# Kernel tuning notes

Hardware: AMD Instinct MI355X
Metric: run time of the kernel (lower is better)

## Reference

```python
"""Hybrid 4-layer causal decoder trunk (YOCO-style dual path).

Layers 0..N_A-1 (self path): sandwich-normed token-mixing sub-layer whose single
combined input projection feeds a multi-scale causal pooling mixer (PoolFormer
style, windows 2/4/8/16) and a 4-head memory cross-attention; then a sandwich-normed
SwiGLU FFN. After the last self-path layer the residual stream is normed once and
projected to ONE shared K/V (rotary on K) for all three dilation head groups.
Layers N_A..DEPTH-1 (cross path): same sub-layer layout, but the main mixer is
LongNet-style dilated sliding-window attention with head groups (128,1),(512,4),
(2048,16) reading the shared K/V; group outputs are weighted by their softmax
denominators.

Inputs:  x (BATCH, SEQ, D_MODEL) f32, mem (BATCH, N_MEM, D_MODEL) f32,
         positions (BATCH, SEQ) int32, plus weights.
Output:  (BATCH, SEQ, D_MODEL).
"""
import jax, jax.numpy as jnp
from jax import lax

D_MODEL = 1024
BATCH = 16
SEQ = 2048
DEPTH = 4

N_MEM = 256
HEAD_DIM = 64
N_MEM_HEADS = 4
MEM_W = N_MEM_HEADS * HEAD_DIM
MAIN_W = D_MODEL - MEM_W
MIX_W = MAIN_W + MEM_W
POOL_WINDOWS = (2, 4, 8, 16)
POOL_GROUP = MAIN_W // len(POOL_WINDOWS)
DIL_PATTERNS = ((128, 1), (512, 4), (2048, 16))
N_GROUPS = len(DIL_PATTERNS)
HEADS_PER_GROUP = MAIN_W // (N_GROUPS * HEAD_DIM)
N_DIL_HEADS = N_GROUPS * HEADS_PER_GROUP
N_A_LAYERS = DEPTH // 2
D_FF = ((8 * D_MODEL + 3 * 256 - 1) // (3 * 256)) * 256
ROPE_THETA = 10000.0
EPS = 1e-6
NEG = -1e30


def rms_norm(x, g):
    xf = x.astype(jnp.float32)
    y = xf * lax.rsqrt(jnp.mean(xf * xf, axis=-1, keepdims=True) + EPS)
    return (y * g.astype(jnp.float32)).astype(x.dtype)


def rope(t, positions):
    half = HEAD_DIM // 2
    freqs = ROPE_THETA ** (-jnp.arange(half, dtype=jnp.float32) / half)
    ang = positions.astype(jnp.float32)[..., None] * freqs
    cos = jnp.cos(ang)[:, :, None, :]
    sin = jnp.sin(ang)[:, :, None, :]
    tf = t.astype(jnp.float32)
    t1, t2 = tf[..., :half], tf[..., half:]
    return jnp.concatenate([t1 * cos - t2 * sin, t1 * sin + t2 * cos], axis=-1).astype(t.dtype)


def pool_mixer(u, w_pool, scale):
    S = u.shape[1]
    uf = u.astype(jnp.float32)
    c = jnp.cumsum(uf, axis=1)
    t = jnp.arange(S)
    outs = []
    for gi, w in enumerate(POOL_WINDOWS):
        sl = slice(gi * POOL_GROUP, (gi + 1) * POOL_GROUP)
        cg = c[..., sl]
        shifted = jnp.pad(cg, ((0, 0), (w, 0), (0, 0)))[:, :S]
        cnt = jnp.minimum(t + 1, w).astype(jnp.float32)[None, :, None]
        outs.append((cg - shifted) / cnt - uf[..., sl])
    p = jnp.stack(outs, axis=2).astype(u.dtype)
    y = jnp.einsum('bsgc,gce->bsge', p, w_pool).reshape(u.shape)
    return y * scale


def to_strided(t, d):
    B, S = t.shape[:2]
    return t.reshape((B, S // d, d) + t.shape[2:]).swapaxes(1, 2)


def kv_blocks(t, d, steps):
    s = to_strided(t, d)
    B, _, L, H, hd = s.shape
    nb = -(-L // steps)
    Lp = nb * steps
    s = jnp.pad(s, ((0, 0), (0, 0), (steps, Lp - L), (0, 0), (0, 0)))
    s = s.reshape(B, d, nb + 1, steps, H, hd)
    return jnp.concatenate([s[:, :, :-1], s[:, :, 1:]], axis=3)


def band_mask(nb, steps):
    i = jnp.arange(steps)[:, None] + steps
    j = jnp.arange(2 * steps)[None, :]
    rel = i - j
    m = (rel >= 0) & (rel <= steps)
    n = jnp.arange(nb)[:, None, None]
    return m[None] & ((n > 0) | (j >= steps)[None])


def dilated_group_attn(q, kk, vv, d, steps):
    B, S, H, hd = q.shape
    L = S // d
    nb = kk.shape[2]
    Lp = nb * steps
    qs = jnp.pad(to_strided(q, d), ((0, 0), (0, 0), (0, Lp - L), (0, 0), (0, 0)))
    qs = qs.reshape(B, d, nb, steps, H, hd)
    s = jnp.einsum('bdnqhe,bdnkhe->bdnhqk', qs, kk).astype(jnp.float32) * (HEAD_DIM ** -0.5)
    s = jnp.where(band_mask(nb, steps)[None, None, :, None], s, NEG)
    lse = jax.nn.logsumexp(s, axis=-1)
    p = jnp.exp(s - lse[..., None]).astype(vv.dtype)
    o = jnp.einsum('bdnhqk,bdnkhe->bdnqhe', p, vv)
    o = o.reshape(B, d, Lp, H, hd)[:, :, :L].swapaxes(1, 2).reshape(B, S, H, hd)
    lse = lse.transpose(0, 1, 2, 4, 3).reshape(B, d, Lp, H)[:, :, :L].swapaxes(1, 2).reshape(B, S, H)
    return o, lse


def build_shared_kv(x, positions, kv_norm, w_kv):
    B, S, _ = x.shape
    kv = rms_norm(x, kv_norm) @ w_kv
    k = rope(kv[..., :MAIN_W].reshape(B, S, N_DIL_HEADS, HEAD_DIM), positions)
    v = kv[..., MAIN_W:].reshape(B, S, N_DIL_HEADS, HEAD_DIM)
    k = k.reshape(B, S, N_GROUPS, HEADS_PER_GROUP, HEAD_DIM)
    v = v.reshape(B, S, N_GROUPS, HEADS_PER_GROUP, HEAD_DIM)
    shared = []
    for g, (win, d) in enumerate(DIL_PATTERNS):
        steps = win // d
        shared.append((kv_blocks(k[:, :, g], d, steps), kv_blocks(v[:, :, g], d, steps)))
    return shared


def dilated_mixer(zq, positions, shared):
    B, S, _ = zq.shape
    q = rope(zq.reshape(B, S, N_DIL_HEADS, HEAD_DIM), positions)
    q = q.reshape(B, S, N_GROUPS, HEADS_PER_GROUP, HEAD_DIM)
    outs, lses = [], []
    for g, (win, d) in enumerate(DIL_PATTERNS):
        kk, vv = shared[g]
        o, l = dilated_group_attn(q[:, :, g], kk, vv, d, win // d)
        outs.append(o)
        lses.append(l)
    o = jnp.stack(outs, axis=2)
    alpha = jax.nn.softmax(jnp.stack(lses, axis=2), axis=2)
    return (o * alpha[..., None].astype(o.dtype)).reshape(B, S, MAIN_W)


def memory_attn(zm, mem, g, w_mkv):
    B, S, _ = zm.shape
    M = mem.shape[1]
    q = zm.reshape(B, S, N_MEM_HEADS, HEAD_DIM)
    kv = rms_norm(mem, g) @ w_mkv
    km = kv[..., :MEM_W].reshape(B, M, N_MEM_HEADS, HEAD_DIM)
    vm = kv[..., MEM_W:].reshape(B, M, N_MEM_HEADS, HEAD_DIM)
    s = jnp.einsum('bshe,bmhe->bhsm', q, km).astype(jnp.float32) * (HEAD_DIM ** -0.5)
    p = jax.nn.softmax(s, axis=-1).astype(vm.dtype)
    return jnp.einsum('bhsm,bmhe->bshe', p, vm).reshape(B, S, MEM_W)


def setup_inputs(seed: int = 0) -> dict:
    key = jax.random.key(seed)
    ks = jax.random.split(key, 14)
    f32 = jnp.float32
    nrm = lambda k, shape, fan: jax.random.normal(k, shape, f32) * (fan ** -0.5)
    return {
        "x": jax.random.normal(ks[0], (BATCH, SEQ, D_MODEL), f32),
        "mem": jax.random.normal(ks[1], (BATCH, N_MEM, D_MODEL), f32),
        "positions": jnp.broadcast_to(jnp.arange(SEQ, dtype=jnp.int32)[None], (BATCH, SEQ)),
        "norm_gains": 1.0 + 0.05 * jax.random.normal(ks[2], (DEPTH, 4, D_MODEL), f32),
        "mem_norm": 1.0 + 0.05 * jax.random.normal(ks[3], (DEPTH, D_MODEL), f32),
        "w_in": nrm(ks[4], (DEPTH, D_MODEL, MIX_W), D_MODEL),
        "w_mem_kv": nrm(ks[5], (DEPTH, D_MODEL, 2 * MEM_W), D_MODEL),
        "w_out": nrm(ks[6], (DEPTH, MIX_W, D_MODEL), MIX_W),
        "w_pool": nrm(ks[7], (N_A_LAYERS, len(POOL_WINDOWS), POOL_GROUP, POOL_GROUP), POOL_GROUP),
        "pool_scale": 1.0 + 0.1 * jax.random.normal(ks[8], (N_A_LAYERS, MAIN_W), f32),
        "kv_norm": 1.0 + 0.05 * jax.random.normal(ks[9], (D_MODEL,), f32),
        "w_kv": nrm(ks[10], (D_MODEL, 2 * MAIN_W), D_MODEL),
        "w_gate_up": nrm(ks[11], (DEPTH, D_MODEL, 2 * D_FF), D_MODEL),
        "w_down": nrm(ks[12], (DEPTH, D_FF, D_MODEL), D_FF),
    }


def reference(x, mem, positions, norm_gains, mem_norm, w_in, w_mem_kv, w_out,
              w_pool, pool_scale, kv_norm, w_kv, w_gate_up, w_down):
    shared = None
    for l in range(DEPTH):
        h = rms_norm(x, norm_gains[l, 0])
        z = h @ w_in[l]
        z_main, z_mem = z[..., :MAIN_W], z[..., MAIN_W:]
        if l < N_A_LAYERS:
            y_main = pool_mixer(z_main, w_pool[l], pool_scale[l])
        else:
            y_main = dilated_mixer(z_main, positions, shared)
        y_mem = memory_attn(z_mem, mem, mem_norm[l], w_mem_kv[l])
        y = jnp.concatenate([y_main, y_mem], axis=-1) @ w_out[l]
        x = x + rms_norm(y, norm_gains[l, 1])
        h = rms_norm(x, norm_gains[l, 2])
        gu = h @ w_gate_up[l]
        y = (jax.nn.silu(gu[..., :D_FF]) * gu[..., D_FF:]) @ w_down[l]
        x = x + rms_norm(y, norm_gains[l, 3])
        if l == N_A_LAYERS - 1:
            shared = build_shared_kv(x, positions, kv_norm, w_kv)
    return x
```

## Files before the change

### kernel.hip

```cpp
#include <hip/hip_runtime.h>
#include <hip/hip_cooperative_groups.h>
#include <cstdio>
#include <cstdint>
namespace cg = cooperative_groups;
namespace pg8 {
#define PG8_LAS __attribute__((address_space(3)))
typedef unsigned short bf16_t;
typedef short bf16x8 __attribute__((ext_vector_type(8)));
typedef float f32x4 __attribute__((ext_vector_type(4)));
typedef unsigned u32x4 __attribute__((ext_vector_type(4)));
constexpr int BM = 256, BK = 64, HALF = 128, HTB = HALF * BK * 2  , STAGE_BYTES = 8 * HTB, NXCD = 8, WGM = 8;

__host__ __device__ __forceinline__ int lds_byte(int r, int c) { const int st = (r >> 4) * 2 + (c >> 5), rr = r & 15, cc = c & 31, ob = rr * 64 + cc * 2; return st * 1024 + (ob ^ (((ob >> 9) & 1) << 5)); }
__host__ __device__ __forceinline__ void stage_rc(int b, int& R, int& C) { const int st = b / 1024, sb = b % 1024, swz = sb ^ (((sb >> 9) & 1) << 5); R = (st >> 1) * 16 + swz / 64; C = (st & 1) * 32 + (swz % 64) / 2; }
__host__ __device__ __forceinline__ int perm32(int rho) { const int n = rho >> 4, i = rho & 15; return 8 * (i >> 2) + 4 * n + (i & 3); }

struct Unit { int pm, pn; };
struct Gemm { const bf16_t* A; const bf16_t* Bt; int M, N, K; };

struct StaticOrder {
    int nM, nN, nwg, G, c;
    __host__ __device__ void init(int M, int N, int G_, int c_) { nM = M / BM; nN = N / BM; nwg = nM * nN; G = G_; c = c_; }
    __host__ __device__ bool next(int i, Unit& u) const {
        const long L = (long)i * G + c; if (L >= nwg) return false;
        int wgid = (int)L; { const int q = nwg / NXCD, r = nwg % NXCD, xcd = wgid % NXCD, off = wgid / NXCD; wgid = (xcd < r ? xcd * (q + 1) : r * (q + 1) + (xcd - r) * q) + off; }
        const int nig = WGM * nN, gid = wgid / nig, fm = gid * WGM, gsz = (nM - fm) < WGM ? (nM - fm) : WGM;
        u.pm = fm + ((wgid % nig) % gsz); u.pn = (wgid % nig) / gsz; return true;
    }
    __device__ __forceinline__ void a_ready(const Unit&) const {}
    __device__ __forceinline__ void done(const Unit&) const {}
};

__device__ __forceinline__ unsigned cvt_pk_bf16(float lo, float hi) { unsigned r; asm volatile("v_cvt_pk_bf16_f32 %0, %1, %2" : "=v"(r) : "v"(lo), "v"(hi)); return r; }
constexpr float C2 = 0.125f * 1.4426950408889634f;
struct EpiAll {
    static constexpr bool PERM = true, AFTER_DRAIN = false;
    int kind; bf16_t* o0; bf16_t* o1; const float* rs; const float* rope;
    __device__ __forceinline__ void operator()(const f32x4 (&acc)[2][2][4][2], const Unit& u, int wr, int wc, int fr, int fq) const {
        const int row0 = u.pm * BM + wr * 64 + fr;
        if (kind <= 2) {
            bf16_t* base; int ldc, colt; bool rp = false; float sc = 1.f;
            if (kind == 0) { base = o0; ldc = 1024; colt = u.pn * 256; if (u.pn == 3) sc = C2; }
            else if (kind == 1) { if (u.pn < 4) { base = o0; ldc = 1024; colt = u.pn * 256; rp = u.pn < 3; sc = C2; } else { base = o1; ldc = 1536; colt = u.pn * 256 - 1024; rp = u.pn < 7; } }
            else { base = o0 + (size_t)(u.pn >> 1) * 4096 * 512; ldc = 512; colt = (u.pn & 1) * 256; }
#pragma unroll
            for (int ai = 0; ai < 2; ++ai)
#pragma unroll
                for (int m = 0; m < 4; ++m) { const int r = row0 + ai * HALF + m * 16; const float rsv = rs[r] * sc;
#pragma unroll
                    for (int bj = 0; bj < 2; ++bj) { const int c = colt + bj * HALF + wc * 32 + fq * 8;
                        f32x4 v0 = acc[ai][bj][m][0] * rsv, v1 = acc[ai][bj][m][1] * rsv;
                        if (rp) { const int j = (c & 63) >> 3; const f32x4 cs = *(const f32x4*)(rope + (size_t)r * 64 + 4 * j), sn = *(const f32x4*)(rope + (size_t)r * 64 + 32 + 4 * j);
                            const f32x4 a = v0 * cs - v1 * sn, b = v0 * sn + v1 * cs; v0 = a; v1 = b; }
                        u32x4 w; w.x = cvt_pk_bf16(v0[0], v0[1]); w.y = cvt_pk_bf16(v0[2], v0[3]); w.z = cvt_pk_bf16(v1[0], v1[1]); w.w = cvt_pk_bf16(v1[2], v1[3]);
                        *(u32x4*)(base + (size_t)r * ldc + c) = w; } }
        } else if (kind == 3) {
#pragma unroll
            for (int ai = 0; ai < 2; ++ai)
#pragma unroll
                for (int m = 0; m < 4; ++m) { const int r = row0 + ai * HALF + m * 16;
#pragma unroll
                    for (int bj = 0; bj < 2; ++bj) { const int c = u.pn * 256 + bj * HALF + wc * 32 + fq * 8;
                        const f32x4 v0 = acc[ai][bj][m][0], v1 = acc[ai][bj][m][1];
                        u32x4 w; w.x = cvt_pk_bf16(v0[0], v0[1]); w.y = cvt_pk_bf16(v0[2], v0[3]); w.z = cvt_pk_bf16(v1[0], v1[1]); w.w = cvt_pk_bf16(v1[2], v1[3]);
                        *(u32x4*)(o0 + (size_t)r * 1024 + c) = w; } }
        } else {
            typedef unsigned u32x2 __attribute__((ext_vector_type(2)));
#pragma unroll
            for (int ai = 0; ai < 2; ++ai)
#pragma unroll
                for (int m = 0; m < 4; ++m) { const int r = row0 + ai * HALF + m * 16; const float rsv = rs[r];
#pragma unroll
                    for (int bj = 0; bj < 2; ++bj) { const int c = u.pn * 128 + bj * 64 + wc * 16 + fq * 4;
                        const f32x4 g = acc[ai][bj][m][0] * rsv, up = acc[ai][bj][m][1] * rsv; f32x4 h;
#pragma unroll
                        for (int t = 0; t < 4; ++t) h[t] = g[t] * __builtin_amdgcn_rcpf(1.f + __builtin_amdgcn_exp2f(-1.4426950408889634f * g[t])) * up[t];
                        u32x2 w; w.x = cvt_pk_bf16(h[0], h[1]); w.y = cvt_pk_bf16(h[2], h[3]);
                        *(u32x2*)(o0 + (size_t)r * 2816 + c) = w; } }
        }
    }
};

template <int KC, class Epi, class Sched, bool ALIGN_EPI = false, bool SP2 = false>
__device__ __forceinline__ void gemm_phase(PG8_LAS unsigned char* lds, const Gemm g, const Sched& S, const Epi& E) {
    int tid_ = threadIdx.x; asm volatile("" : "+v"(tid_));
    const int tid = tid_, wid = __builtin_amdgcn_readfirstlane(tid >> 6), lane = tid & 63, wr = wid >> 2, wc = wid & 3, fr = lane & 15, fq = lane >> 4;
    constexpr int K = KC, nt = K / BK;
    unsigned voffA[2], voffB[2];
#pragma unroll
    for (int i = 0; i < 2; ++i) { int R, C; stage_rc(tid * 16 + i * 8192, R, C); const int Rb = Epi::PERM ? ((R & ~31) + perm32(R & 31)) : R;
        voffA[i] = (unsigned)(R * K + C) * 2u; voffB[i] = (unsigned)(Rb * K + C) * 2u; }
    const size_t kstep = (size_t)(BK * 2);
    const size_t hstep = (size_t)HALF * K * 2;
    const size_t tstep = 2 * hstep;
    const unsigned ldsw = (unsigned)wid * 1024u;
    const int aoff = lds_byte(wr * 64 + fr, fq * 8), boff = lds_byte(wc * 32 + fr, fq * 8);
#define PG8_SA(b, h) (((b) * 2 + (h)) * HTB)
#define PG8_SB(b, h) ((4 + (b) * 2 + (h)) * HTB)
#define PG8_STAGE(bufoff, gbase, voff) do { _Pragma("unroll") for (int _i = 0; _i < 2; ++_i) \
        __builtin_amdgcn_global_load_lds((const unsigned*)((const char*)(gbase) + (voff)[_i]), (PG8_LAS unsigned*)(lds + (bufoff) + ldsw + _i * 8192), 16, 0, 0); } while (0)
#define PG8_LDA(dst, b, h) do { _Pragma("unroll") for (int m = 0; m < 4; ++m) _Pragma("unroll") for (int k = 0; k < 2; ++k) dst[m][k] = *(const PG8_LAS bf16x8*)(lds + PG8_SA(b, h) + aoff + m * 2048 + k * 1024); } while (0)
#define PG8_LDB(dst, b, h) do { _Pragma("unroll") for (int n = 0; n < 2; ++n) _Pragma("unroll") for (int k = 0; k < 2; ++k) dst[n][k] = *(const PG8_LAS bf16x8*)(lds + PG8_SB(b, h) + boff + n * 2048 + k * 1024); } while (0)
#define PG8_MMA(ai, bj, At, Bt) do { __builtin_amdgcn_s_setprio(1); _Pragma("unroll") for (int m = 0; m < 4; ++m) _Pragma("unroll") for (int n = 0; n < 2; ++n) _Pragma("unroll") for (int k = 0; k < 2; ++k) \
        acc[ai][bj][m][n] = __builtin_amdgcn_mfma_f32_16x16x32_bf16(Bt[n][k], At[m][k], acc[ai][bj][m][n], 0, 0, 0); __builtin_amdgcn_s_setprio(0); } while (0)
#define PG8_WAIT_V(n) asm volatile("s_waitcnt vmcnt(" #n ")" ::: "memory")
#define PG8_WAIT_L(n) asm volatile("s_waitcnt lgkmcnt(" #n ")" ::: "memory")
#define PG8_BAR __builtin_amdgcn_s_barrier()
#define PG8_SCHED __builtin_amdgcn_sched_barrier(0)
    Unit cur, nxt; int ui = 0;
    if (!S.next(0, cur)) return;
    f32x4 acc[2][2][4][2];
#pragma unroll
    for (int a = 0; a < 2; ++a)
#pragma unroll
        for (int b = 0; b < 2; ++b)
#pragma unroll
            for (int m = 0; m < 4; ++m)
#pragma unroll
                for (int n = 0; n < 2; ++n) acc[a][b][m][n] = (f32x4){0.f, 0.f, 0.f, 0.f};
    bf16x8 At[4][2], B0[2][2], B1[2][2];
    const char* cA = (const char*)g.A + (size_t)cur.pm * tstep; const char* cB = (const char*)g.Bt + (size_t)cur.pn * tstep;
    S.a_ready(cur);
    if constexpr (SP2) {
        PG8_STAGE(PG8_SB(0, 0), cB, voffB); PG8_STAGE(PG8_SB(0, 1), cB + hstep, voffB); PG8_STAGE(PG8_SA(0, 0), cA, voffA); PG8_STAGE(PG8_SA(0, 1), cA + hstep, voffA);
        if (wr == 1) PG8_BAR;
        PG8_WAIT_V(2); PG8_BAR;
        PG8_STAGE(PG8_SB(1, 0), cB + kstep, voffB); PG8_STAGE(PG8_SA(1, 0), cA + kstep, voffA); PG8_STAGE(PG8_SB(1, 1), cB + hstep + kstep, voffB);
        PG8_WAIT_V(6); PG8_BAR;
    } else {
        PG8_STAGE(PG8_SB(0, 0), cB, voffB); PG8_STAGE(PG8_SA(0, 0), cA, voffA); PG8_STAGE(PG8_SB(0, 1), cB + hstep, voffB); PG8_STAGE(PG8_SA(0, 1), cA + hstep, voffA);
        if (wr == 1) PG8_BAR;
        PG8_WAIT_V(4); PG8_BAR;
        PG8_STAGE(PG8_SB(1, 0), cB + kstep, voffB); PG8_STAGE(PG8_SA(1, 0), cA + kstep, voffA); PG8_STAGE(PG8_SB(1, 1), cB + hstep + kstep, voffB);
        PG8_WAIT_V(6); PG8_BAR;
    }
    for (;;) {
        const bool has_next = S.next(ui + 1, nxt);
        const char* nA = has_next ? (const char*)g.A + (size_t)nxt.pm * tstep : cA; const char* nB = has_next ? (const char*)g.Bt + (size_t)nxt.pn * tstep : cB;
        for (int t = 0; t < nt; t += 2) {
            const bool last = (t == nt - 2);
            const char* a1 = cA + (size_t)(t + 1) * kstep;
            const char* a2 = last ? nA : cA + (size_t)(t + 2) * kstep; const char* b2 = last ? nB : cB + (size_t)(t + 2) * kstep;
            const char* a3 = a2 + kstep; const char* b3 = b2 + kstep;
            if (last && has_next) S.a_ready(nxt);
            if constexpr (SP2) {
            PG8_LDB(B0, 0, 0); PG8_LDB(B1, 0, 1); PG8_SCHED; PG8_LDA(At, 0, 0); PG8_STAGE(PG8_SA(1, 1), a1 + hstep, voffA);
            PG8_WAIT_V(8); PG8_WAIT_L(0); PG8_BAR; PG8_MMA(0, 0, At, B0); PG8_MMA(0, 1, At, B1); PG8_BAR; PG8_SCHED;
            PG8_LDA(At, 0, 1); PG8_STAGE(PG8_SB(0, 0), b2, voffB); PG8_STAGE(PG8_SB(0, 1), b2 + hstep, voffB); PG8_STAGE(PG8_SA(0, 0), a2, voffA);
            PG8_WAIT_V(8); PG8_WAIT_L(0); PG8_BAR; PG8_MMA(1, 0, At, B0); PG8_MMA(1, 1, At, B1); PG8_BAR; PG8_SCHED;
            PG8_LDB(B0, 1, 0); PG8_LDB(B1, 1, 1); PG8_SCHED; PG8_LDA(At, 1, 0); PG8_STAGE(PG8_SA(0, 1), a2 + hstep, voffA);
            PG8_WAIT_V(8); PG8_WAIT_L(0); PG8_BAR; PG8_MMA(0, 0, At, B0); PG8_MMA(0, 1, At, B1); PG8_BAR; PG8_SCHED;
            PG8_LDA(At, 1, 1); PG8_STAGE(PG8_SB(1, 0), b3, voffB); PG8_STAGE(PG8_SB(1, 1), b3 + hstep, voffB); PG8_STAGE(PG8_SA(1, 0), a3, voffA);
            PG8_WAIT_V(8); PG8_WAIT_L(0); PG8_BAR; PG8_MMA(1, 0, At, B0); PG8_MMA(1, 1, At, B1); PG8_BAR; PG8_SCHED;
            } else {
            PG8_LDB(B0, 0, 0); PG8_SCHED; PG8_LDA(At, 0, 0); PG8_STAGE(PG8_SA(1, 1), a1 + hstep, voffA);
            PG8_WAIT_L(8); PG8_BAR; PG8_WAIT_L(0); PG8_MMA(0, 0, At, B0); PG8_BAR; PG8_SCHED;
            PG8_LDB(B1, 0, 1); PG8_STAGE(PG8_SB(0, 0), b2, voffB);
            PG8_BAR; PG8_WAIT_L(0); PG8_MMA(0, 1, At, B1); PG8_BAR;
            PG8_LDA(At, 0, 1); PG8_STAGE(PG8_SA(0, 0), a2, voffA);
            PG8_BAR; PG8_WAIT_L(0); PG8_MMA(1, 0, At, B0); PG8_BAR; PG8_SCHED;
            PG8_STAGE(PG8_SB(0, 1), b2 + hstep, voffB);
            PG8_WAIT_V(6); PG8_BAR; PG8_MMA(1, 1, At, B1); PG8_BAR;
            PG8_LDB(B0, 1, 0); PG8_SCHED; PG8_LDA(At, 1, 0); PG8_STAGE(PG8_SA(0, 1), a2 + hstep, voffA);
            PG8_WAIT_L(8); PG8_BAR; PG8_WAIT_L(0); PG8_MMA(0, 0, At, B0); PG8_BAR; PG8_SCHED;
            PG8_LDB(B1, 1, 1); PG8_STAGE(PG8_SB(1, 0), b3, voffB);
            PG8_BAR; PG8_WAIT_L(0); PG8_MMA(0, 1, At, B1); PG8_BAR;
            PG8_LDA(At, 1, 1); PG8_STAGE(PG8_SA(1, 0), a3, voffA);
            PG8_BAR; PG8_WAIT_L(0); PG8_MMA(1, 0, At, B0); PG8_BAR; PG8_SCHED;
            PG8_STAGE(PG8_SB(1, 1), b3 + hstep, voffB);
            PG8_WAIT_V(6); PG8_BAR; PG8_MMA(1, 1, At, B1); PG8_BAR;
            }
        }
        if constexpr (ALIGN_EPI) { if (wr == 0) PG8_BAR; }
        if constexpr (!Epi::AFTER_DRAIN) { E(acc, cur, wr, wc, fr, fq); S.done(cur); }
        if (!has_next) break;
#pragma unroll
        for (int a = 0; a < 2; ++a)
#pragma unroll
            for (int b = 0; b < 2; ++b)
#pragma unroll
                for (int m = 0; m < 4; ++m)
#pragma unroll
                    for (int n = 0; n < 2; ++n) acc[a][b][m][n] = (f32x4){0.f, 0.f, 0.f, 0.f};
        cur = nxt; cA = nA; cB = nB; ++ui;
        if constexpr (ALIGN_EPI) { if (wr == 1) PG8_BAR; }
    }
    PG8_WAIT_V(0);
    if constexpr (!ALIGN_EPI) { if (wr == 0) PG8_BAR; }
    PG8_BAR;
    if constexpr (Epi::AFTER_DRAIN) { E.fused(acc, cur, wr, wc, fr, fq, lds, wid, lane); S.done(cur); }
#undef PG8_SA
#undef PG8_SB
#undef PG8_STAGE
#undef PG8_LDA
#undef PG8_LDB
#undef PG8_MMA
#undef PG8_WAIT_V
#undef PG8_WAIT_L
#undef PG8_BAR
#undef PG8_SCHED
}
}
#define LAS __attribute__((address_space(3)))
typedef unsigned short bf16;
typedef float f32x4 __attribute__((ext_vector_type(4)));
typedef short bf16x8 __attribute__((ext_vector_type(8)));
typedef unsigned u32x4 __attribute__((ext_vector_type(4)));
typedef unsigned u32x2 __attribute__((ext_vector_type(2)));
typedef short v4i16_t __attribute__((ext_vector_type(4)));
constexpr int DM = 1024, NB = 16, SEQ = 2048, MT = NB * SEQ, NMEM = 256, MMEM = NB * NMEM, DFF = 2816, MAINW = 768;
constexpr float EPS = 1e-6f;
constexpr size_t MiB = 1u << 20;
constexpr size_t WS_SSQ = 0, WS_RX = 1 * MiB, WS_RMEM = 1 * MiB + 256 * 1024, WS_LSE = 2 * MiB, WS_ROPE = 4 * MiB, WS_MEMB = 12 * MiB, WS_KVM = 20 * MiB;
constexpr size_t WS_W = 36 * MiB, WL_STRIDE = 24 * MiB, WL_IN = 0, WL_OUT = 5 * MiB, WL_GU = 7 * MiB, WL_DOWN = 18 * MiB;
constexpr size_t WS_WMKV = 132 * MiB, WS_WPOOL = 136 * MiB, WS_XY = 138 * MiB, WS_KVS = 202 * MiB, WS_BIG = 298 * MiB, WS_Z = WS_BIG, WS_YCAT = WS_BIG + 64 * MiB, WS_A = WS_BIG, WS_END = 490 * MiB;
constexpr int NTHREADS = 512, LDS_BYTES = 147456;

__device__ __forceinline__ float wave_sum(float v) {
#pragma unroll
    for (int o = 1; o < 64; o <<= 1) v += __shfl_xor(v, o);
    return v;
}
__device__ __forceinline__ unsigned pk2(float lo, float hi) { return pg8::cvt_pk_bf16(lo, hi); }
__device__ __forceinline__ float bflo(unsigned w) { return __uint_as_float(w << 16); }
__device__ __forceinline__ float bfhi(unsigned w) { return __uint_as_float(w & 0xffff0000u); }
#define LDS_WAIT() asm volatile("s_waitcnt lgkmcnt(0)" ::: "memory")

struct Args {
    const float *x, *mem; const int* pos; const float *norm_gains, *mem_norm, *w_in, *w_mem_kv, *w_out, *w_pool, *pool_scale, *kv_norm, *w_kv, *w_gate_up, *w_down;
    float* out; unsigned char* ws;
};

__device__ __forceinline__ int src_col(int mode, int p) {
    if (mode == 1) { const int q = p >> 3, t = p & 7; return (t < 4) ? (4 * q + t) : (DFF + 4 * q + (t - 4)); }
    if (mode == 2 && p < MAINW) { const int hb = p & ~63, j = (p & 63) >> 3, t = p & 7; return hb + ((t < 4) ? (4 * j + t) : (32 + 4 * j + (t - 4))); }
    return p;
}
__device__ __forceinline__ void tr_item(const float* W, int ldw, int K, const float* gain, int mode, bf16* WT, LAS float* scr, int item, int nblk, int lane) {
    const int kb = item / nblk, nb = item % nblk, k0 = 64 * kb, n0 = 32 * nb;
    const int sc = src_col(mode, n0 + (lane & 31));
#pragma unroll 8
    for (int i = 0; i < 32; ++i) { const int kk = 2 * i + (lane >> 5); scr[kk * 33 + (lane & 31)] = W[(size_t)(k0 + kk) * ldw + sc]; }
    LDS_WAIT(); asm volatile("" ::: "memory");
    const int c = lane & 7;
    f32x4 g0 = {1.f, 1.f, 1.f, 1.f}, g1 = g0;
    if (gain) { g0 = *(const f32x4*)(gain + k0 + 8 * c); g1 = *(const f32x4*)(gain + k0 + 8 * c + 4); }
#pragma unroll
    for (int j = 0; j < 4; ++j) { const int n = (lane >> 3) + 8 * j; const LAS float* s = scr + (8 * c) * 33 + n;
        u32x4 o; o.x = pk2(s[0 * 33] * g0[0], s[1 * 33] * g0[1]); o.y = pk2(s[2 * 33] * g0[2], s[3 * 33] * g0[3]); o.z = pk2(s[4 * 33] * g1[0], s[5 * 33] * g1[1]); o.w = pk2(s[6 * 33] * g1[2], s[7 * 33] * g1[3]);
        *(u32x4*)(WT + (size_t)(n0 + n) * K + k0 + 8 * c) = o; }
    LDS_WAIT(); asm volatile("" ::: "memory");
}
__device__ __forceinline__ void row_prep(const float* xrow, bf16* orow, float* rs, int lane) {
    const f32x4* xr = (const f32x4*)xrow + lane; f32x4 v[4]; float s = 0.f;
#pragma unroll
    for (int j = 0; j < 4; ++j) { v[j] = xr[64 * j]; s += (v[j][0] * v[j][0] + v[j][1] * v[j][1]) + (v[j][2] * v[j][2] + v[j][3] * v[j][3]); }
    s = wave_sum(s);
    u32x2* o8 = (u32x2*)orow + lane;
#pragma unroll
    for (int j = 0; j < 4; ++j) { u32x2 w; w.x = pk2(v[j][0], v[j][1]); w.y = pk2(v[j][2], v[j][3]); o8[64 * j] = w; }
    if (lane == 0) *rs = 1.0f / sqrtf(s * (1.f / DM) + EPS);
}
__device__ __forceinline__ void p0_prologue(const Args& A, LAS unsigned char* lds, int tid, int wid, int lane) {
    unsigned char* ws = A.ws;
    LAS float* scr = (LAS float*)(lds + wid * 16384);
    const int gw = blockIdx.x * 8 + wid, NGW = gridDim.x * 8;
    constexpr int I_IN = 16 * 32, I_OUT = 16 * 32, I_GU = 16 * 176, I_DOWN = 44 * 32, I_MKV = 16 * 16, I_L = I_IN + I_OUT + I_GU + I_DOWN + I_MKV, I_KV = 16 * 48, I_POOL = 3 * 6;
    constexpr int NITEMS = 4 * I_L + I_KV + 8 * I_POOL;
    for (int it = gw; it < NITEMS; it += NGW) {
        if (it < 4 * I_L) {
            const int l = it / I_L; int r = it % I_L; unsigned char* wl = ws + WS_W + (size_t)l * WL_STRIDE;
            if (r < I_IN) { tr_item(A.w_in + (size_t)l * DM * DM, DM, DM, A.norm_gains + (l * 4 + 0) * DM, l >= 2 ? 2 : 0, (bf16*)(wl + WL_IN), scr, r, 32, lane); continue; } r -= I_IN;
            if (r < I_OUT) { tr_item(A.w_out + (size_t)l * DM * DM, DM, DM, nullptr, 0, (bf16*)(wl + WL_OUT), scr, r, 32, lane); continue; } r -= I_OUT;
            if (r < I_GU) { tr_item(A.w_gate_up + (size_t)l * DM * 2 * DFF, 2 * DFF, DM, A.norm_gains + (l * 4 + 2) * DM, 1, (bf16*)(wl + WL_GU), scr, r, 176, lane); continue; } r -= I_GU;
            if (r < I_DOWN) { tr_item(A.w_down + (size_t)l * DFF * DM, DM, DFF, nullptr, 0, (bf16*)(wl + WL_DOWN), scr, r, 32, lane); continue; } r -= I_DOWN;
            tr_item(A.w_mem_kv + (size_t)l * DM * 512, 512, DM, A.mem_norm + l * DM, 0, (bf16*)(ws + WS_WMKV) + (size_t)l * 512 * DM, scr, r, 16, lane);
        } else {
            int r = it - 4 * I_L;
            if (r < I_KV) { tr_item(A.w_kv, 2 * MAINW, DM, A.kv_norm, 2, (bf16*)(ws + WS_W + 2 * WL_STRIDE + WL_IN) + (size_t)DM * DM, scr, r, 48, lane); continue; } r -= I_KV;
            const int mi = r / I_POOL; r %= I_POOL;
            tr_item(A.w_pool + (size_t)mi * 192 * 192, 192, 192, nullptr, 0, (bf16*)(ws + WS_WPOOL) + (size_t)mi * 192 * 192, scr, r, 6, lane);
        }
    }
    for (int m = gw; m < MT; m += NGW) row_prep(A.x + (size_t)m * DM, (bf16*)(ws + WS_XY) + (size_t)m * DM, (float*)(ws + WS_RX) + m, lane);
    for (int m = gw; m < MMEM; m += NGW) row_prep(A.mem + (size_t)m * DM, (bf16*)(ws + WS_MEMB) + (size_t)m * DM, (float*)(ws + WS_RMEM) + m, lane);
    const int gt = blockIdx.x * NTHREADS + tid, NGT = gridDim.x * NTHREADS;
    float* rope = (float*)(ws + WS_ROPE);
    for (int it = gt; it < MT * 32; it += NGT) { const int tok = it >> 5, i = it & 31;
        const float freq = exp2f(-(float)i * (13.287712379549449f / 32.f));
        const float ang = (float)A.pos[tok] * freq;
        double t = (double)ang * 0.15915494309189535; t -= rint(t);
        const float rr = (float)(t * 6.283185307179586);
        rope[(size_t)tok * 64 + i] = __cosf(rr); rope[(size_t)tok * 64 + 32 + i] = __sinf(rr); }
}

__device__ __forceinline__ void pool_unit(LAS unsigned char* lds, int u, const bf16* z, const bf16* wpT, const float* scale, bf16* ycat, int tid, int wid, int lane) {
    const int tile = u >> 2, g = u & 3, w = 2 << g, tok0 = tile * 128, s0 = tok0 & (SEQ - 1);
    constexpr int PSTR = 400;
    for (int it = tid; it < 128 * 24; it += NTHREADS) { const int row = it / 24, ch = it % 24, tok = tok0 + row; const int s = s0 + row;
        const int nwin = (s + 1 < w) ? (s + 1) : w;
        float a[8] = {0.f, 0.f, 0.f, 0.f, 0.f, 0.f, 0.f, 0.f};
        const bf16* zp = z + (size_t)tok * DM + g * 192 + ch * 8;
        const u32x4 self = *(const u32x4*)zp;
        for (int k = 0; k < nwin; ++k) { const u32x4 v = *(const u32x4*)(zp - (size_t)k * DM);
            a[0] += bflo(v.x); a[1] += bfhi(v.x); a[2] += bflo(v.y); a[3] += bfhi(v.y); a[4] += bflo(v.z); a[5] += bfhi(v.z); a[6] += bflo(v.w); a[7] += bfhi(v.w); }
        const float inv = 1.0f / (float)nwin;
        u32x4 o; o.x = pk2(a[0] * inv - bflo(self.x), a[1] * inv - bfhi(self.x)); o.y = pk2(a[2] * inv - bflo(self.y), a[3] * inv - bfhi(self.y));
        o.z = pk2(a[4] * inv - bflo(self.z), a[5] * inv - bfhi(self.z)); o.w = pk2(a[6] * inv - bflo(self.w), a[7] * inv - bfhi(self.w));
        *(LAS u32x4*)(lds + row * PSTR + ch * 16) = o; }
    __syncthreads();
    const int fr = lane & 15, fq = lane >> 4;
    f32x4 acc[12];
#pragma unroll
    for (int nt = 0; nt < 12; ++nt) acc[nt] = (f32x4){0.f, 0.f, 0.f, 0.f};
    const bf16* wg = wpT + (size_t)g * 192 * 192 + (size_t)fr * 192 + 8 * fq;
#pragma unroll
    for (int ks = 0; ks < 6; ++ks) { const bf16x8 af = *(const LAS bf16x8*)(lds + (16 * wid + fr) * PSTR + 64 * ks + 16 * fq);
#pragma unroll
        for (int nt = 0; nt < 12; ++nt) { const bf16x8 bfrag = *(const bf16x8*)(wg + (size_t)nt * 16 * 192 + 32 * ks);
            acc[nt] = __builtin_amdgcn_mfma_f32_16x16x32_bf16(bfrag, af, acc[nt], 0, 0, 0); } }
    bf16* orow = ycat + (size_t)(tok0 + 16 * wid + fr) * DM + g * 192 + 4 * fq;
#pragma unroll
    for (int nt = 0; nt < 12; ++nt) { const f32x4 sc = *(const f32x4*)(scale + g * 192 + 16 * nt + 4 * fq); const f32x4 v = acc[nt] * sc;
        u32x2 o; o.x = pk2(v[0], v[1]); o.y = pk2(v[2], v[3]); *(u32x2*)(orow + 16 * nt) = o; }
    __syncthreads();
}

template <int MODE> __device__ __forceinline__ void attn_unit(LAS unsigned char* lds, int u, const bf16* zq, const bf16* kvbase, bf16* ycat, float* lse, int tid, int wid, int lane) {
    constexpr int KSTR = 144, VOFF = 256 * KSTR;
    int b, qcol, d = 1, r = 0, n = 0, gh = 0, qt0 = 0; int kpitch, kcol, vcol;
    if (MODE == 0) { b = u / 192; const int rem = u % 192; gh = rem >> 4; const int rn = rem & 15, g = gh >> 2; d = (g == 0) ? 1 : (g == 1) ? 4 : 16; const int nb = 16 / d; r = rn / nb; n = rn % nb;
        qcol = gh * 64; kpitch = 1536; kcol = gh * 64; vcol = MAINW + gh * 64; }
    else { b = u >> 6; const int rem = u & 63, h = rem >> 4; qt0 = (rem & 15) * 128; qcol = MAINW + h * 64; kpitch = 512; kcol = h * 64; vcol = 256 + h * 64; }
#pragma unroll
    for (int i = 0; i < 4; ++i) { const int idx = tid + NTHREADS * i, row = idx >> 3, ch = idx & 7; size_t tok;
        if (MODE == 0) { int lk = 128 * (n - 1) + row; lk = lk < 0 ? 0 : lk; tok = (size_t)b * SEQ + (size_t)lk * d + r; } else tok = (size_t)b * NMEM + row;
        const bf16* kp = kvbase + tok * kpitch + ch * 8;
        const u32x4 kv = *(const u32x4*)(kp + kcol), vv = *(const u32x4*)(kp + vcol);
        *(LAS u32x4*)(lds + row * KSTR + ch * 16) = kv; *(LAS u32x4*)(lds + VOFF + row * KSTR + ch * 16) = vv; }
    const int fr = lane & 15, fq = lane >> 4;
    const int iq = 16 * wid + fr;
    const size_t qtok = (MODE == 0) ? ((size_t)b * SEQ + (size_t)(128 * n + iq) * d + r) : ((size_t)b * SEQ + qt0 + iq);
    bf16x8 qf[2];
    qf[0] = *(const bf16x8*)(zq + qtok * DM + qcol + 8 * fq); qf[1] = *(const bf16x8*)(zq + qtok * DM + qcol + 32 + 8 * fq);
    __syncthreads();
    constexpr int NT = (MODE == 0) ? 10 : 16;
    const int kt0 = (MODE == 0) ? (wid & ~1) : 0;
    f32x4 s[NT];
#pragma unroll
    for (int kt = 0; kt < NT; ++kt) { const int row = 16 * (kt0 + kt) + fr;
        const bf16x8 a0 = *(const LAS bf16x8*)(lds + row * KSTR + 16 * fq), a1 = *(const LAS bf16x8*)(lds + row * KSTR + 64 + 16 * fq);
        s[kt] = __builtin_amdgcn_mfma_f32_16x16x32_bf16(a0, qf[0], (f32x4){0.f, 0.f, 0.f, 0.f}, 0, 0, 0);
        s[kt] = __builtin_amdgcn_mfma_f32_16x16x32_bf16(a1, qf[1], s[kt], 0, 0, 0); }
    float mx = -3.0e38f;
#pragma unroll
    for (int kt = 0; kt < NT; ++kt)
#pragma unroll
        for (int jj = 0; jj < 4; ++jj) {
            if (MODE == 0) { const int j = 16 * (kt0 + kt) + 4 * fq + jj, rel = iq + 128 - j; const bool ok = (rel >= 0) && (rel <= 128) && (n > 0 || j >= 128); s[kt][jj] = ok ? s[kt][jj] : -1.0e30f; }
            mx = fmaxf(mx, s[kt][jj]); }
    mx = fmaxf(mx, __shfl_xor(mx, 16)); mx = fmaxf(mx, __shfl_xor(mx, 32));
    float sum = 0.f;
#pragma unroll
    for (int kt = 0; kt < NT; ++kt)
#pragma unroll
        for (int jj = 0; jj < 4; ++jj) { const float p = __builtin_amdgcn_exp2f(s[kt][jj] - mx); s[kt][jj] = p; sum += p; }
    sum += __shfl_xor(sum, 16); sum += __shfl_xor(sum, 32);
    f32x4 o[4];
#pragma unroll
    for (int dt = 0; dt < 4; ++dt) o[dt] = (f32x4){0.f, 0.f, 0.f, 0.f};
    const int q4 = (lane & 15) >> 2, p4 = lane & 3;
#pragma unroll
    for (int k = 0; k < NT / 2; ++k) {
        u32x4 pw; pw.x = pk2(s[2 * k][0], s[2 * k][1]); pw.y = pk2(s[2 * k][2], s[2 * k][3]); pw.z = pk2(s[2 * k + 1][0], s[2 * k + 1][1]); pw.w = pk2(s[2 * k + 1][2], s[2 * k + 1][3]);
        const bf16x8 pf = __builtin_bit_cast(bf16x8, pw);
        const int rowb = 16 * kt0 + 32 * k + 4 * fq + q4;
#pragma unroll
        for (int dt = 0; dt < 4; ++dt) { LAS unsigned char* vp = lds + VOFF + rowb * KSTR + (16 * dt + 4 * p4) * 2;
            const v4i16_t lo = __builtin_amdgcn_ds_read_tr16_b64_v4i16((LAS v4i16_t*)vp), hi = __builtin_amdgcn_ds_read_tr16_b64_v4i16((LAS v4i16_t*)(vp + 16 * KSTR));
            const bf16x8 vf = (bf16x8){lo[0], lo[1], lo[2], lo[3], hi[0], hi[1], hi[2], hi[3]};
            o[dt] = __builtin_amdgcn_mfma_f32_16x16x32_bf16(vf, pf, o[dt], 0, 0, 0); } }
    const float inv = 1.0f / sum;
    bf16* op = ycat + qtok * DM + qcol + 4 * fq;
#pragma unroll
    for (int dt = 0; dt < 4; ++dt) { u32x2 w; w.x = pk2(o[dt][0] * inv, o[dt][1] * inv); w.y = pk2(o[dt][2] * inv, o[dt][3] * inv); *(u32x2*)(op + 16 * dt) = w; }
    if (MODE == 0) { if (fq == 0) lse[qtok * 12 + gh] = (mx + __log2f(sum)) * 0.6931471805599453f; }
    __syncthreads();
}

constexpr int STASH_OFF = 131072;
__device__ __forceinline__ unsigned char* ldp(LAS unsigned char* lds, int i) {
    const volatile LAS unsigned* p = (const volatile LAS unsigned*)(lds + STASH_OFF + 8 * i);
    const unsigned lo = __builtin_amdgcn_readfirstlane(p[0]), hi = __builtin_amdgcn_readfirstlane(p[1]);
    return (unsigned char*)(((unsigned long long)hi << 32) | lo);
}
enum { SL_WS = 0, SL_X = 1, SL_OUT = 2, SL_NG = 3, SL_PSC = 4 };
__global__ void __launch_bounds__(NTHREADS, 2) yoco_fwd(Args A) {
    extern __shared__ __attribute__((aligned(16))) unsigned char lds_raw[];
    cg::grid_group grid = cg::this_grid();
    LAS unsigned char* lds = (LAS unsigned char*)lds_raw;
    {
        const int tid = threadIdx.x, lane = tid & 63, wid = __builtin_amdgcn_readfirstlane(tid >> 6);
        if (tid == 0) { LAS unsigned long long* sl = (LAS unsigned long long*)(lds + STASH_OFF);
            sl[SL_WS] = (unsigned long long)A.ws; sl[SL_X] = (unsigned long long)A.x; sl[SL_OUT] = (unsigned long long)A.out; sl[SL_NG] = (unsigned long long)A.norm_gains; sl[SL_PSC] = (unsigned long long)A.pool_scale; }
        p0_prologue(A, lds, tid, wid, lane);
    }
    grid.sync();

    for (int step = -1; step < 16; ++step) {
        const int l = step >> 2, k = (step < 0) ? -1 : (step & 3);
        {
            unsigned char* ws = ldp(lds, SL_WS);
            const unsigned char* wl = ws + WS_W + (size_t)(step < 0 ? 0 : l) * WL_STRIDE;
            bf16* XY = (bf16*)(ws + WS_XY);
            pg8::Gemm g; pg8::EpiAll E; E.rope = (const float*)(ws + WS_ROPE); E.o1 = (bf16*)(ws + WS_KVS); E.rs = (const float*)(ws + WS_RX);
            const int G = gridDim.x;
            if (k == 3) {
                g = pg8::Gemm{(const bf16*)(ws + WS_A), (const bf16*)(wl + WL_DOWN), MT, DM, DFF}; E.kind = 3; E.o0 = XY;
                pg8::StaticOrder S; S.init(g.M, g.N, G, (int)blockIdx.x);
                pg8::gemm_phase<DFF, pg8::EpiAll, pg8::StaticOrder, true, true>(lds, g, S, E);
            } else {
                if (step < 0) { g = pg8::Gemm{(const bf16*)(ws + WS_MEMB), (const bf16*)(ws + WS_WMKV), MMEM, 2048, DM}; E.kind = 2; E.o0 = (bf16*)(ws + WS_KVM); E.rs = (const float*)(ws + WS_RMEM); }
                else if (k == 0) { g = pg8::Gemm{XY, (const bf16*)(wl + WL_IN), MT, (l == 2) ? 2560 : 1024, DM}; E.kind = (l >= 2) ? 1 : 0; E.o0 = (bf16*)(ws + WS_Z); }
                else if (k == 1) { g = pg8::Gemm{(const bf16*)(ws + WS_YCAT), (const bf16*)(wl + WL_OUT), MT, DM, DM}; E.kind = 3; E.o0 = XY; }
                else { g = pg8::Gemm{XY, (const bf16*)(wl + WL_GU), MT, 2 * DFF, DM}; E.kind = 4; E.o0 = (bf16*)(ws + WS_A); }
                pg8::StaticOrder S; S.init(g.M, g.N, G, (int)blockIdx.x);
                pg8::gemm_phase<DM, pg8::EpiAll, pg8::StaticOrder, true, true>(lds, g, S, E);
            }
        }
        if (step < 0) continue;
        grid.sync();
        int tid_ = threadIdx.x; asm volatile("" : "+v"(tid_));
        const int tid = tid_, lane = tid & 63, wid = __builtin_amdgcn_readfirstlane(tid >> 6);
        const int G = gridDim.x;
        unsigned char* ws = ldp(lds, SL_WS);
        bf16* XY = (bf16*)(ws + WS_XY); bf16* Z = (bf16*)(ws + WS_Z); bf16* YCAT = (bf16*)(ws + WS_YCAT); float* LSE = (float*)(ws + WS_LSE);
        if (k == 0) {
            const bf16* kvm_l = (const bf16*)(ws + WS_KVM) + (size_t)l * MMEM * 512;
            if (l < 2) {
                const bf16* wpT = (const bf16*)(ws + WS_WPOOL) + (size_t)l * 4 * 192 * 192; const float* psc = (const float*)ldp(lds, SL_PSC) + l * MAINW;
                for (int u = blockIdx.x; u < 1024 + 1024; u += G) {
                    if (u < 1024) pool_unit(lds, u, Z, wpT, psc, YCAT, tid, wid, lane);
                    else attn_unit<1>(lds, u - 1024, Z, kvm_l, YCAT, LSE, tid, wid, lane);
                }
                grid.sync();
            } else {
                const bf16* KVS = (const bf16*)(ws + WS_KVS);
                for (int u = blockIdx.x; u < 3072 + 1024; u += G) {
                    if (u < 3072) attn_unit<0>(lds, u, Z, KVS, YCAT, LSE, tid, wid, lane);
                    else attn_unit<1>(lds, u - 3072, Z, kvm_l, YCAT, LSE, tid, wid, lane);
                }
                grid.sync();
                const int gt = blockIdx.x * NTHREADS + tid, NGT = G * NTHREADS;
                for (int it = gt; it < MT * 96; it += NGT) { const int tok = it / 96, ch = it % 96, head = ch >> 3, gg = head >> 2, h = head & 3;
                    const float l0 = LSE[(size_t)tok * 12 + h], l1 = LSE[(size_t)tok * 12 + 4 + h], l2 = LSE[(size_t)tok * 12 + 8 + h];
                    const float m = fmaxf(l0, fmaxf(l1, l2)); const float e0 = __expf(l0 - m), e1 = __expf(l1 - m), e2 = __expf(l2 - m);
                    const float al = ((gg == 0) ? e0 : (gg == 1) ? e1 : e2) / (e0 + e1 + e2);
                    u32x4* p = (u32x4*)(YCAT + (size_t)tok * DM + ch * 8); const u32x4 v = *p; u32x4 o;
                    o.x = pk2(bflo(v.x) * al, bfhi(v.x) * al); o.y = pk2(bflo(v.y) * al, bfhi(v.y) * al); o.z = pk2(bflo(v.z) * al, bfhi(v.z) * al); o.w = pk2(bflo(v.w) * al, bfhi(v.w) * al); *p = o; }
                grid.sync();
            }
        } else if (k == 1 || k == 3) {
            const int gw = blockIdx.x * 8 + wid, NGW = G * 8;
            float* out = (float*)ldp(lds, SL_OUT);
            const float* xs = (step == 1) ? (const float*)ldp(lds, SL_X) : out; const float* gain = (const float*)ldp(lds, SL_NG) + (l * 4 + k) * DM;
            float* RX = (float*)(ws + WS_RX);
            for (int m = gw; m < MT; m += NGW) {
                const f32x4* xr = (const f32x4*)(xs + (size_t)m * DM) + lane; u32x2* yr = (u32x2*)(XY + (size_t)m * DM) + lane; f32x4* orow = (f32x4*)(out + (size_t)m * DM) + lane;
                u32x2 yy[4]; float sy = 0.f;
#pragma unroll
                for (int j = 0; j < 4; ++j) { yy[j] = yr[64 * j]; const float a = bflo(yy[j].x), b = bfhi(yy[j].x), c = bflo(yy[j].y), d = bfhi(yy[j].y); sy += (a * a + b * b) + (c * c + d * d); }
                sy = wave_sum(sy);
                const float ry = 1.0f / sqrtf(sy * (1.f / DM) + EPS); float s = 0.f; f32x4 v[4];
#pragma unroll
                for (int j = 0; j < 4; ++j) { const f32x4 xv = xr[64 * j]; const u32x2 yv = yy[j]; const f32x4 gv = *((const f32x4*)gain + lane + 64 * j);
                    v[j][0] = xv[0] + bflo(yv.x) * ry * gv[0]; v[j][1] = xv[1] + bfhi(yv.x) * ry * gv[1]; v[j][2] = xv[2] + bflo(yv.y) * ry * gv[2]; v[j][3] = xv[3] + bfhi(yv.y) * ry * gv[3];
                    s += (v[j][0] * v[j][0] + v[j][1] * v[j][1]) + (v[j][2] * v[j][2] + v[j][3] * v[j][3]); }
                s = wave_sum(s);
#pragma unroll
                for (int j = 0; j < 4; ++j) { orow[64 * j] = v[j]; u32x2 w; w.x = pk2(v[j][0], v[j][1]); w.y = pk2(v[j][2], v[j][3]); yr[64 * j] = w; }
                if (lane == 0) RX[m] = 1.0f / sqrtf(s * (1.f / DM) + EPS);
            }
            grid.sync();
        }
    }
}

extern "C" void kernel_launch(void* const* d_in, const int* in_sizes, int n_in, void* d_out, int out_size, void* d_ws, size_t ws_size, hipStream_t stream) {
    static int grid = 0;
    if (grid == 0) {
        if (n_in != 14 || out_size != MT * DM || ws_size < WS_END) { fprintf(stderr, "kernel_launch: unexpected shapes (n_in %d, out %d, ws %zu)\n", n_in, out_size, ws_size); grid = -1; return; }
        int dev = 0, cus = 0, per_cu = 0;
        (void)hipGetDevice(&dev); (void)hipDeviceGetAttribute(&cus, hipDeviceAttributeMultiprocessorCount, dev);
        (void)hipFuncSetAttribute((const void*)yoco_fwd, hipFuncAttributeMaxDynamicSharedMemorySize, LDS_BYTES);
        (void)hipOccupancyMaxActiveBlocksPerMultiprocessor(&per_cu, (const void*)yoco_fwd, NTHREADS, LDS_BYTES);
        if (per_cu < 1) per_cu = 1;
        grid = cus * per_cu;
    }
    if (grid < 0) return;
    Args a{};
    a.x = (const float*)d_in[0]; a.mem = (const float*)d_in[1]; a.pos = (const int*)d_in[2]; a.norm_gains = (const float*)d_in[3]; a.mem_norm = (const float*)d_in[4];
    a.w_in = (const float*)d_in[5]; a.w_mem_kv = (const float*)d_in[6]; a.w_out = (const float*)d_in[7]; a.w_pool = (const float*)d_in[8]; a.pool_scale = (const float*)d_in[9];
    a.kv_norm = (const float*)d_in[10]; a.w_kv = (const float*)d_in[11]; a.w_gate_up = (const float*)d_in[12]; a.w_down = (const float*)d_in[13];
    a.out = (float*)d_out; a.ws = (unsigned char*)d_ws;
    void* args[] = {&a};
    hipError_t e = hipLaunchCooperativeKernel((const void*)yoco_fwd, dim3(grid), dim3(NTHREADS), args, LDS_BYTES, stream);
    if (e != hipSuccess) fprintf(stderr, "kernel_launch: cooperative launch failed: %s (grid %d)\n", hipGetErrorString(e), grid);
}
```

Baseline: 4.594 ms.

## Replace cooperative grid.sync with hierarchical per-XCD atomic barrier

Swaps every in-loop grid.sync for a custom two-level barrier. Blocks first arrive on a counter for their own XCD; the last arrival per XCD then joins a top-level counter, and completion is broadcast through per-XCD generation words kept in the workspace. The goal is to cut the cross-die atomic traffic and latency of the roughly thirty grid-wide syncs in the persistent kernel. The barrier words are zeroed at the start of the workspace and the kernel relies on spin timeouts, which risks clobbering other workspace data and breaking silently if a spin cap is hit.

```diff
diff --git a/kernel.hip b/kernel.hip
--- a/kernel.hip
+++ b/kernel.hip
@@ -388,6 +388,75 @@
     __syncthreads();
 }
 
+#define RLX_AGENT __ATOMIC_RELAXED, __HIP_MEMORY_SCOPE_AGENT
+#define XB_TMO      128
+#define XB_XCNT(j)  (256  + 64 * (j))
+#define XB_XSUB(j)  (1280 + 64 * (j))
+#define XB_XGEN(j)  (2304 + 64 * (j))
+#define XB_TOP      3328
+#define XB_TOPGEN   3392
+#define XCD_BAR_WORDS 3456
+#define XB_SPIN_CAP (1u << 18)
+
+__device__ __forceinline__ unsigned xb_ld(unsigned* p)              { return __hip_atomic_load(p, __ATOMIC_RELAXED, __HIP_MEMORY_SCOPE_AGENT); }
+__device__ __forceinline__ unsigned xb_add(unsigned* p, unsigned v) { return __hip_atomic_fetch_add(p, v, __ATOMIC_RELAXED, __HIP_MEMORY_SCOPE_AGENT); }
+__device__ __forceinline__ unsigned xb_xcc_id() { return (unsigned)__builtin_amdgcn_s_getreg((3 << 11) | 20) & 0xFu; }
+#define XB_SPIN(cond, bar) do { unsigned _sp = 0; while (cond) { __builtin_amdgcn_s_sleep(1); \
+    if ((++_sp & 255u) == 0u) { if (xb_ld(&(bar)[XB_TMO])) break; if (_sp > XB_SPIN_CAP) { atomicAdd(&(bar)[XB_TMO], 1u); break; } } } } while (0)
+
+struct XcdBarrier {
+    unsigned* bar; unsigned x;
+    volatile LAS unsigned* st;
+};
+
+__device__ __forceinline__ XcdBarrier xcd_barrier_post(unsigned* bar, volatile LAS unsigned* st) {
+    XcdBarrier b; b.bar = bar; b.x = xb_xcc_id(); b.st = st;
+    if (threadIdx.x == 0) (void)xb_add(&bar[XB_XCNT(b.x)], 1u);
+    return b;
+}
+__device__ __forceinline__ void xcd_barrier_complete(unsigned* bar, unsigned x, unsigned& nloc, unsigned& nx) {
+    const unsigned G = gridDim.x * gridDim.y * gridDim.z;
+    unsigned sum, cnt, mine, sp = 0u;
+    for (;;) {
+        sum = 0u; cnt = 0u; mine = 0u;
+#pragma unroll
+        for (unsigned j = 0; j < 16; ++j) { const unsigned c = xb_ld(&bar[XB_XCNT(j)]); sum += c; cnt += (c > 0u) ? 1u : 0u; mine = (j == x) ? c : mine; }
+        if (sum == G) break;
+        __builtin_amdgcn_s_sleep(1);
+        if ((++sp & 255u) == 0u) { if (xb_ld(&bar[XB_TMO])) break; if (sp > XB_SPIN_CAP) { atomicAdd(&bar[XB_TMO], 1u); break; } }
+    }
+    nloc = mine > 0u ? mine : 1u; nx = cnt > 0u ? cnt : 1u;
+}
+
+__device__ __forceinline__ void xcd_barrier(const XcdBarrier& b) {
+    asm volatile("s_waitcnt vmcnt(0)" ::: "memory");
+    __syncthreads();
+    if (threadIdx.x == 0) {
+        unsigned* bar = b.bar;
+        __builtin_amdgcn_s_waitcnt(0);
+        unsigned nloc = b.st[0], nx = b.st[1];
+        if (nloc == 0u) { xcd_barrier_complete(bar, b.x, nloc, nx); b.st[0] = nloc; b.st[1] = nx; }
+        const unsigned old = xb_add(&bar[XB_XSUB(b.x)], 1u);
+        const unsigned gen = old / nloc;
+        if (old + 1u == (gen + 1u) * nloc) {
+            __builtin_amdgcn_fence(__ATOMIC_RELEASE, "agent");
+            asm volatile("s_waitcnt vmcnt(0)" ::: "memory");
+            const unsigned og = xb_add(&bar[XB_TOP], 1u);
+            const unsigned tg = og / nx;
+            if (og + 1u == (tg + 1u) * nx) xb_add(&bar[XB_TOPGEN], 1u);
+            else XB_SPIN(xb_ld(&bar[XB_TOPGEN]) == tg, bar);
+            __builtin_amdgcn_fence(__ATOMIC_ACQUIRE, "agent");
+            xb_add(&bar[XB_XGEN(b.x)], 1u);
+            asm volatile("s_waitcnt vmcnt(0)" ::: "memory");
+        } else {
+            XB_SPIN(xb_ld(&bar[XB_XGEN(b.x)]) == gen, bar);
+            __builtin_amdgcn_fence(__ATOMIC_ACQUIRE, "agent");
+            asm volatile("s_waitcnt vmcnt(0)" ::: "memory");
+        }
+    }
+    __syncthreads();
+}
+
 constexpr int STASH_OFF = 131072;
 __device__ __forceinline__ unsigned char* ldp(LAS unsigned char* lds, int i) {
     const volatile LAS unsigned* p = (const volatile LAS unsigned*)(lds + STASH_OFF + 8 * i);
@@ -401,11 +470,15 @@
     LAS unsigned char* lds = (LAS unsigned char*)lds_raw;
     {
         const int tid = threadIdx.x, lane = tid & 63, wid = __builtin_amdgcn_readfirstlane(tid >> 6);
+        if (blockIdx.x == 0) { unsigned* bw = (unsigned*)A.ws; for (int i = tid; i < XCD_BAR_WORDS; i += NTHREADS) bw[i] = 0u; }
+        if (tid == 0) { ((volatile LAS unsigned*)(lds + STASH_OFF + 256))[0] = 0u; ((volatile LAS unsigned*)(lds + STASH_OFF + 256))[1] = 0u; }
         if (tid == 0) { LAS unsigned long long* sl = (LAS unsigned long long*)(lds + STASH_OFF);
             sl[SL_WS] = (unsigned long long)A.ws; sl[SL_X] = (unsigned long long)A.x; sl[SL_OUT] = (unsigned long long)A.out; sl[SL_NG] = (unsigned long long)A.norm_gains; sl[SL_PSC] = (unsigned long long)A.pool_scale; }
         p0_prologue(A, lds, tid, wid, lane);
     }
     grid.sync();
+    (void)xcd_barrier_post((unsigned*)ldp(lds, SL_WS), (volatile LAS unsigned*)(lds + STASH_OFF + 256));
+#define XBAR() do { XcdBarrier b_; b_.bar = (unsigned*)ldp(lds, SL_WS); b_.x = xb_xcc_id(); b_.st = (volatile LAS unsigned*)(lds + STASH_OFF + 256); xcd_barrier(b_); } while (0)
 
     for (int step = -1; step < 16; ++step) {
         const int l = step >> 2, k = (step < 0) ? -1 : (step & 3);
@@ -429,7 +502,7 @@
             }
         }
         if (step < 0) continue;
-        grid.sync();
+        XBAR();
         int tid_ = threadIdx.x; asm volatile("" : "+v"(tid_));
         const int tid = tid_, lane = tid & 63, wid = __builtin_amdgcn_readfirstlane(tid >> 6);
         const int G = gridDim.x;
@@ -443,14 +516,14 @@
                     if (u < 1024) pool_unit(lds, u, Z, wpT, psc, YCAT, tid, wid, lane);
                     else attn_unit<1>(lds, u - 1024, Z, kvm_l, YCAT, LSE, tid, wid, lane);
                 }
-                grid.sync();
+                XBAR();
             } else {
                 const bf16* KVS = (const bf16*)(ws + WS_KVS);
                 for (int u = blockIdx.x; u < 3072 + 1024; u += G) {
                     if (u < 3072) attn_unit<0>(lds, u, Z, KVS, YCAT, LSE, tid, wid, lane);
                     else attn_unit<1>(lds, u - 3072, Z, kvm_l, YCAT, LSE, tid, wid, lane);
                 }
-                grid.sync();
+                XBAR();
                 const int gt = blockIdx.x * NTHREADS + tid, NGT = G * NTHREADS;
                 for (int it = gt; it < MT * 96; it += NGT) { const int tok = it / 96, ch = it % 96, head = ch >> 3, gg = head >> 2, h = head & 3;
                     const float l0 = LSE[(size_t)tok * 12 + h], l1 = LSE[(size_t)tok * 12 + 4 + h], l2 = LSE[(size_t)tok * 12 + 8 + h];
@@ -458,7 +531,7 @@
                     const float al = ((gg == 0) ? e0 : (gg == 1) ? e1 : e2) / (e0 + e1 + e2);
                     u32x4* p = (u32x4*)(YCAT + (size_t)tok * DM + ch * 8); const u32x4 v = *p; u32x4 o;
                     o.x = pk2(bflo(v.x) * al, bfhi(v.x) * al); o.y = pk2(bflo(v.y) * al, bfhi(v.y) * al); o.z = pk2(bflo(v.z) * al, bfhi(v.z) * al); o.w = pk2(bflo(v.w) * al, bfhi(v.w) * al); *p = o; }
-                grid.sync();
+                XBAR();
             }
         } else if (k == 1 || k == 3) {
             const int gw = blockIdx.x * 8 + wid, NGW = G * 8;
@@ -481,7 +554,7 @@
                 for (int j = 0; j < 4; ++j) { orow[64 * j] = v[j]; u32x2 w; w.x = pk2(v[j][0], v[j][1]); w.y = pk2(v[j][2], v[j][3]); yr[64 * j] = w; }
                 if (lane == 0) RX[m] = 1.0f / sqrtf(s * (1.f / DM) + EPS);
             }
-            grid.sync();
+            XBAR();
         }
     }
 }
```

New measurement: 3.972 ms. 1.16x faster.
